# Performance work log

Hardware: AMD Instinct MI355X
Metric: run time of the kernel (lower is better)

Reference implementation:

```python
import jax
import jax.numpy as jnp
from jax import lax

D_MODEL = 1024
BATCH = 8
SEQ = 4096
DEPTH = 2

CTX_LEN = 256
GRID_W = 64
N_MOD = 6
RMS_EPS = 1e-6
NEG_INF = -1e30
D_POOL = D_MODEL // 2
POOL_WINDOWS = (2, 4, 8, 16)
D_POOL_GROUP = D_POOL // len(POOL_WINDOWS)
NA_HEAD_DIM = 64
D_NA = D_MODEL - D_POOL
NA_HEADS = D_NA // NA_HEAD_DIM
WIN_R = 8
WIN_C = 16
D_IN_EVEN = D_POOL + 3 * D_NA
RW_HEAD = 64
RW_HEADS = D_MODEL // RW_HEAD
DECAY_LORA = 64
AAA_LORA = 64
GATE_LORA = 128
GN_EPS = 64e-5
D_FF = 4 * D_MODEL


def rms_norm(x, g):
    xf = x.astype(jnp.float32)
    y = xf * lax.rsqrt(jnp.mean(xf * xf, axis=-1, keepdims=True) + RMS_EPS)
    return (y * g.astype(jnp.float32)).astype(x.dtype)


def modulate(h, shift, scale):
    return h * (1 + scale) + shift


def squared_relu_mlp(h, w1, w2):
    return jnp.square(jax.nn.relu(h @ w1)) @ w2


def split_heads(t, n_heads, head_dim):
    return t.reshape(t.shape[0], t.shape[1], n_heads, head_dim)


def pool_mixer(u, pool_w, pool_scale):
    L = u.shape[1]
    uf = u.astype(jnp.float32)
    cs = jnp.concatenate([jnp.zeros_like(uf[:, :1]), jnp.cumsum(uf, axis=1)], axis=1)
    t = jnp.arange(L)
    outs = []
    for gi, w in enumerate(POOL_WINDOWS):
        lo = jnp.clip(t - w // 2, 0, L)
        hi = jnp.clip(t + w // 2, 0, L)
        sl = slice(gi * D_POOL_GROUP, (gi + 1) * D_POOL_GROUP)
        csg = cs[..., sl]
        mean = (jnp.take(csg, hi, axis=1) - jnp.take(csg, lo, axis=1)) / (hi - lo).astype(jnp.float32)[None, :, None]
        outs.append((mean - uf[..., sl]).astype(u.dtype) @ pool_w[gi])
    return jnp.concatenate(outs, axis=-1) * pool_scale


def context_attention(q, k, v):
    B, L = q.shape[:2]
    s = jnp.einsum('bqhd,bkhd->bhqk', q, k).astype(jnp.float32) * (NA_HEAD_DIM ** -0.5)
    p = jax.nn.softmax(s, axis=-1).astype(v.dtype)
    return jnp.einsum('bhqk,bkhd->bqhd', p, v).reshape(B, L, D_NA)


def neighbourhood_attention(q, k, v, k_ctx, v_ctx, rpb):
    B, L = q.shape[:2]
    rows = L // GRID_W
    kr = min(WIN_R, rows)
    scale = NA_HEAD_DIM ** -0.5
    grid = lambda t: t.reshape(B, rows, GRID_W, NA_HEADS, NA_HEAD_DIM)
    qg, kg, vg = grid(q), grid(k), grid(v)
    col = jnp.arange(GRID_W)
    c_start = jnp.clip(col - WIN_C // 2, 0, GRID_W - WIN_C)
    col_ok = (col[None, :] >= c_start[:, None]) & (col[None, :] < c_start[:, None] + WIN_C)
    dc_idx = jnp.clip(col[None, :] - col[:, None], -(WIN_C - 1), WIN_C - 1) + WIN_C - 1
    rpb_c = rpb.astype(jnp.float32)[:, :, dc_idx]

    def row_block(args):
        q_row, r = args
        start = jnp.clip(r - kr // 2, 0, rows - kr)
        k_band = lax.dynamic_slice_in_dim(kg, start, kr, axis=1)
        v_band = lax.dynamic_slice_in_dim(vg, start, kr, axis=1)
        s_lat = jnp.einsum('bqhd,brkhd->bhqrk', q_row, k_band).astype(jnp.float32) * scale
        dr_idx = start + jnp.arange(kr) - r + WIN_R - 1
        bias = jnp.take(rpb_c, dr_idx, axis=1).transpose(0, 2, 1, 3)
        s_lat = jnp.where(col_ok[:, None, :], s_lat + bias, NEG_INF)
        s_ctx = jnp.einsum('bqhd,bchd->bhqc', q_row, k_ctx).astype(jnp.float32) * scale
        s = jnp.concatenate([s_lat.reshape(B, NA_HEADS, GRID_W, kr * GRID_W), s_ctx], axis=-1)
        p = jax.nn.softmax(s, axis=-1).astype(v.dtype)
        p_lat = p[..., :kr * GRID_W].reshape(B, NA_HEADS, GRID_W, kr, GRID_W)
        p_ctx = p[..., kr * GRID_W:]
        return (jnp.einsum('bhqrk,brkhd->bqhd', p_lat, v_band)
                + jnp.einsum('bhqc,bchd->bqhd', p_ctx, v_ctx))

    out = lax.map(row_block, (jnp.moveaxis(qg, 1, 0), jnp.arange(rows)))
    return jnp.moveaxis(out, 0, 1).reshape(B, L, D_NA)


def even_mixer(h, hc, w_in, w_out, pool_w, pool_scale, rpb, with_ctx):
    heads = lambda t: split_heads(t, NA_HEADS, NA_HEAD_DIM)
    u = h @ w_in
    q = heads(u[..., D_POOL:D_POOL + D_NA])
    k = heads(u[..., D_POOL + D_NA:D_POOL + 2 * D_NA])
    v = heads(u[..., D_POOL + 2 * D_NA:])
    if with_ctx:
        uc = hc @ w_in
        kv_c = uc[..., D_POOL + D_NA:]
    else:
        kv_c = hc @ w_in[:, D_POOL + D_NA:]
    k_c, v_c = heads(kv_c[..., :D_NA]), heads(kv_c[..., D_NA:])
    y = jnp.concatenate([pool_mixer(u[..., :D_POOL], pool_w, pool_scale),
                         neighbourhood_attention(q, k, v, k_c, v_c, rpb)], axis=-1) @ w_out
    if with_ctx:
        yc = jnp.concatenate([pool_mixer(uc[..., :D_POOL], pool_w, pool_scale),
                              context_attention(heads(uc[..., D_POOL:D_POOL + D_NA]), k_c, v_c)], axis=-1) @ w_out
    else:
        yc = None
    return y, yc


def centred_shift(x):
    prev = jnp.pad(x[:, :-1], ((0, 0), (1, 0), (0, 0)))
    nxt = jnp.pad(x[:, 1:], ((0, 0), (0, 1), (0, 0)))
    return 0.5 * (prev + nxt) - x


def rwkv_features(h, mu, wr, wk, wv, w0, w1, w2, a0, a1, a2, g1, g2, k_k, k_a, with_rg):
    B, L, _ = h.shape
    heads = lambda t: split_heads(t, RW_HEADS, RW_HEAD).astype(jnp.float32)
    xx = centred_shift(h)
    mix = lambda j: h + xx * mu[j]
    xw, xk, xv, xa = mix(1), mix(2), mix(3), mix(4)
    k = xk @ wk
    v = heads(xv @ wv)
    kk = heads(k * k_k)
    kk = kk * lax.rsqrt(jnp.maximum(jnp.sum(kk * kk, axis=-1, keepdims=True), 1e-24))
    kh = heads(k)
    k_a_h = k_a.reshape(RW_HEADS, RW_HEAD).astype(jnp.float32)
    dirs = []
    for d in range(2):
        w_raw = heads(w0[d] + jnp.tanh(xw @ w1[d]) @ w2[d])
        decay = jnp.exp(-jnp.exp(-jax.nn.softplus(-w_raw) - 0.5))
        a = jax.nn.sigmoid(heads(a0[d] + (xa @ a1[d]) @ a2[d]))
        k_d = kh * (1 + (a - 1) * k_a_h)
        dirs.append((decay, k_d, a))
    if with_rg:
        r = heads(mix(0) @ wr)
        g = jax.nn.sigmoid(mix(5) @ g1) @ g2
    else:
        r, g = None, None
    return v, kk, dirs, r, g


def wkv_scan(s0, decay, k, v, kk, a, r, reverse):
    tm = lambda t: jnp.moveaxis(t.astype(jnp.float32), 1, 0)
    emit = r is not None
    xs = (tm(decay), tm(k), tm(v), tm(kk), tm(kk * a)) + ((tm(r),) if emit else ())

    def step(S, inp):
        w_t, k_t, v_t, kk_t, kka_t = inp[:5]
        S = (S * w_t[:, :, None, :]
             - jnp.einsum('bhij,bhj->bhi', S, kk_t)[..., None] * kka_t[:, :, None, :]
             + v_t[..., None] * k_t[:, :, None, :])
        y = jnp.einsum('bhij,bhj->bhi', S, inp[5]) if emit else None
        return S, y

    S, ys = lax.scan(step, s0, xs, reverse=reverse)
    return S, (jnp.moveaxis(ys, 0, 1) if emit else None)


def rwkv_readout(y, r, k_sum, v, g, r_k, ln_g, ln_b, wo, dtype):
    B, L = y.shape[:2]
    mean = jnp.mean(y, axis=-1, keepdims=True)
    var = jnp.mean(jnp.square(y - mean), axis=-1, keepdims=True)
    yn = ((y - mean) * lax.rsqrt(var + GN_EPS)).reshape(B, L, D_MODEL) * ln_g + ln_b
    bonus = (jnp.sum(r * k_sum * r_k.astype(jnp.float32), axis=-1, keepdims=True) * v).reshape(B, L, D_MODEL)
    return ((yn + bonus) * g).astype(dtype) @ wo


def odd_mixer(h, hc, mu, wr, wk, wv, wo, w0, w1, w2, a0, a1, a2, g1, g2, k_k, k_a, r_k, ln_g, ln_b, with_ctx):
    feat = lambda t, rg: rwkv_features(t, mu, wr, wk, wv, w0, w1, w2, a0, a1, a2, g1, g2, k_k, k_a, rg)
    v, kk, dirs, r, g = feat(h, True)
    v_c, kk_c, dirs_c, r_c, g_c = feat(hc, with_ctx)
    s0 = jnp.zeros((h.shape[0], RW_HEADS, RW_HEAD, RW_HEAD), jnp.float32)
    ys, ys_c = [], []
    for d, reverse in enumerate((False, True)):
        decay_c, k_dc, a_c = dirs_c[d]
        s_ctx, y_c = wkv_scan(s0, decay_c, k_dc, v_c, kk_c, a_c, r_c, reverse)
        decay, k_d, a = dirs[d]
        _, y_d = wkv_scan(s_ctx, decay, k_d, v, kk, a, r, reverse)
        ys.append(y_d)
        ys_c.append(y_c)
    y = rwkv_readout(ys[0] + ys[1], r, dirs[0][1] + dirs[1][1], v, g, r_k, ln_g, ln_b, wo, h.dtype)
    if with_ctx:
        yc = rwkv_readout(ys_c[0] + ys_c[1], r_c, dirs_c[0][1] + dirs_c[1][1], v_c, g_c, r_k, ln_g, ln_b, wo, hc.dtype)
    else:
        yc = None
    return y, yc


def setup_inputs(seed: int = 0) -> dict:
    key = jax.random.key(seed)
    ks = iter(jax.random.split(key, 40))
    n_even = (DEPTH + 1) // 2
    n_odd = DEPTH // 2
    D = D_MODEL
    nrm = lambda shape, s: jax.random.normal(next(ks), shape, jnp.float32) * s
    return {
        "x": nrm((BATCH, SEQ, D), 1.0),
        "c": nrm((BATCH, D), 1.0),
        "ctx": nrm((BATCH, CTX_LEN, D), 1.0),
        "c_ctx": nrm((D,), 1.0),
        "ada_w": nrm((DEPTH, D, N_MOD * D), 0.5 * D ** -0.5),
        "ada_b": nrm((DEPTH, N_MOD * D), 0.02),
        "norm_g": 1.0 + nrm((DEPTH, 4, D), 0.1),
        "mlp_w1": nrm((DEPTH, D, D_FF), D ** -0.5),
        "mlp_w2": nrm((DEPTH, D_FF, D), D_FF ** -0.5),
        "ev_w_in": nrm((n_even, D, D_IN_EVEN), D ** -0.5),
        "ev_w_out": nrm((n_even, D, D), D ** -0.5),
        "ev_pool_w": nrm((n_even, len(POOL_WINDOWS), D_POOL_GROUP, D_POOL_GROUP), D_POOL_GROUP ** -0.5),
        "ev_pool_scale": 1.0 + nrm((n_even, D_POOL), 0.1),
        "ev_rpb": nrm((n_even, NA_HEADS, 2 * WIN_R - 1, 2 * WIN_C - 1), 0.1),
        "rw_mu": jax.random.uniform(next(ks), (n_odd, 6, D), jnp.float32),
        "rw_wr": nrm((n_odd, D, D), D ** -0.5),
        "rw_wk": nrm((n_odd, D, D), D ** -0.5),
        "rw_wv": nrm((n_odd, D, D), D ** -0.5),
        "rw_wo": nrm((n_odd, D, D), D ** -0.5),
        "rw_w0": -2.0 + nrm((n_odd, 2, D), 0.5),
        "rw_w1": nrm((n_odd, 2, D, DECAY_LORA), D ** -0.5),
        "rw_w2": nrm((n_odd, 2, DECAY_LORA, D), 0.1 * DECAY_LORA ** -0.5),
        "rw_a0": nrm((n_odd, 2, D), 0.1),
        "rw_a1": nrm((n_odd, 2, D, AAA_LORA), D ** -0.5),
        "rw_a2": nrm((n_odd, 2, AAA_LORA, D), 0.1 * AAA_LORA ** -0.5),
        "rw_g1": nrm((n_odd, D, GATE_LORA), D ** -0.5),
        "rw_g2": nrm((n_odd, GATE_LORA, D), GATE_LORA ** -0.5),
        "rw_kk": 0.85 + nrm((n_odd, D), 0.05),
        "rw_ka": 1.0 + nrm((n_odd, D), 0.05),
        "rw_rk": nrm((n_odd, RW_HEADS, RW_HEAD), 0.1),
        "rw_lng": 1.0 + nrm((n_odd, D), 0.1),
        "rw_lnb": nrm((n_odd, D), 0.01),
    }


def reference(x, c, ctx, c_ctx, ada_w, ada_b, norm_g, mlp_w1, mlp_w2,
              ev_w_in, ev_w_out, ev_pool_w, ev_pool_scale, ev_rpb,
              rw_mu, rw_wr, rw_wk, rw_wv, rw_wo, rw_w0, rw_w1, rw_w2,
              rw_a0, rw_a1, rw_a2, rw_g1, rw_g2, rw_kk, rw_ka, rw_rk, rw_lng, rw_lnb):
# ... rest of the reference not shown
```

## Files before the change

kernel.hip:

```cpp
#include <hip/hip_runtime.h>
#include <hip/hip_cooperative_groups.h>
#include <cstdio>
namespace cg = cooperative_groups;

typedef _Float16 half_t;
typedef _Float16 h8 __attribute__((ext_vector_type(8)));
typedef _Float16 h4 __attribute__((ext_vector_type(4)));
typedef _Float16 h2 __attribute__((ext_vector_type(2)));
typedef float f4 __attribute__((ext_vector_type(4)));

#define RL 32768
#define RC 2048
#define RT 34816
#define MIB (1ull << 20)
#define OFF_WIN (0 * MIB)
#define OFF_WOUT (4 * MIB)
#define OFF_M1 (7 * MIB)
#define OFF_M2 (23 * MIB)
#define OFF_WR (39 * MIB)
#define OFF_WK (41 * MIB)
#define OFF_WV (43 * MIB)
#define OFF_WO (45 * MIB)
#define OFF_L1 (47 * MIB)
#define OFF_W2 (48 * MIB)
// ... 457 lines not shown
  }
}

__device__ __forceinline__ int p8_lds_byte(int r, int c) {
  const int st = (r >> 4) * 2 + (c >> 5), rr = r & 15, cc = c & 31, ob = rr * 64 + cc * 2;
  return st * 1024 + (ob ^ (((ob >> 9) & 1) << 5));
}
__device__ __forceinline__ void p8_stage_rc(int b, int& R, int& C) {
  const int st = b / 1024, sb = b % 1024, swz = sb ^ (((sb >> 9) & 1) << 5);
  R = (st >> 1) * 16 + swz / 64;
  C = (st & 1) * 32 + (swz % 64) / 2;
}
__device__ __forceinline__ void gemm_tile8(const GemmTile& g, char* smem) {
  constexpr int HT = 128 * 64;
  half_t* shm = (half_t*)smem;
  const int tid = tidx();
  const int wid = tid >> 6, lane = tid & 63, wr = wid >> 2, wc = wid & 3, fr = lane & 15, fq = lane >> 4;
  const half_t* A = g.A;
  const half_t* Bt = g.Bt;
  const int lda = g.lda, ldb = g.lda;
#define P8_SA(b, h) (shm + ((b) * 2 + (h)) * HT)
#define P8_SB(b, h) (shm + (4 + (b) * 2 + (h)) * HT)
  int sr0, sc0, sr1, sc1;
  p8_stage_rc(tid * 16, sr0, sc0);
  p8_stage_rc(tid * 16 + 8192, sr1, sc1);
  const int ao0 = sr0 * lda + sc0, ao1 = sr1 * lda + sc1;
#define bo0 ao0
#define bo1 ao1
#define P8_STAGE_A(Pp, br, kt)                                                                                   \
  {                                                                                                              \
    const half_t* gb_ = A + (size_t)(br) * lda + (size_t)(kt) * 64;                                              \
    __builtin_amdgcn_global_load_lds((const unsigned*)(gb_ + ao0), (unsigned*)((char*)(Pp) + tid * 16), 16, 0, 0);        \
    __builtin_amdgcn_global_load_lds((const unsigned*)(gb_ + ao1), (unsigned*)((char*)(Pp) + tid * 16 + 8192), 16, 0, 0); \
  }
#define P8_STAGE_B(Pp, br, kt)                                                                                   \
  {                                                                                                              \
    const half_t* gb_ = Bt + (size_t)(br) * ldb + (size_t)(kt) * 64;                                             \
    __builtin_amdgcn_global_load_lds((const unsigned*)(gb_ + bo0), (unsigned*)((char*)(Pp) + tid * 16), 16, 0, 0);        \
    __builtin_amdgcn_global_load_lds((const unsigned*)(gb_ + bo1), (unsigned*)((char*)(Pp) + tid * 16 + 8192), 16, 0, 0); \
  }
  const char* abase = smem + p8_lds_byte(wr * 64 + fr, fq * 8);
  const char* bbase = smem + 4 * HT * 2 + p8_lds_byte(wc * 32 + fr, fq * 8);
#define P8_LDA(dst, b, h)                                                                                        \
  _Pragma("unroll") for (int m = 0; m < 4; ++m) _Pragma("unroll") for (int k = 0; k < 2; ++k)                    \
      dst[m][k] = *(const h8*)(abase + ((b) * 2 + (h)) * (HT * 2) + (m * 2 + k) * 1024);
#define P8_LDB(dst, b, h)                                                                                        \
  _Pragma("unroll") for (int n = 0; n < 2; ++n) _Pragma("unroll") for (int k = 0; k < 2; ++k)                    \
      dst[n][k] = *(const h8*)(bbase + ((b) * 2 + (h)) * (HT * 2) + (n * 2 + k) * 1024);
#define P8_MMA(ai, bj, Af, Bf)                                                                                   \
  {                                                                                                              \
    __builtin_amdgcn_s_setprio(1);                                                                               \
    _Pragma("unroll") for (int m = 0; m < 4; ++m) _Pragma("unroll") for (int n = 0; n < 2; ++n)                  \
        _Pragma("unroll") for (int k = 0; k < 2; ++k)                                                            \
            acc[ai][bj][m][n] = __builtin_amdgcn_mfma_f32_16x16x32_f16(Bf[n][k], Af[m][k], acc[ai][bj][m][n], 0, 0, 0); \
    __builtin_amdgcn_s_setprio(0);                                                                               \
  }
#define P8_WAIT_V(n) asm volatile("s_waitcnt vmcnt(" #n ")" ::: "memory")
#define P8_WAIT_L(n) asm volatile("s_waitcnt lgkmcnt(" #n ")" ::: "memory")
#define P8_BAR __builtin_amdgcn_s_barrier()
#define P8_SCHED __builtin_amdgcn_sched_barrier(0)

  f4 acc[2][2][4][2];
#pragma unroll
  for (int i0 = 0; i0 < 2; ++i0)
#pragma unroll
    for (int i1 = 0; i1 < 2; ++i1)
#pragma unroll
      for (int i2 = 0; i2 < 4; ++i2)
#pragma unroll
        for (int i3 = 0; i3 < 2; ++i3) acc[i0][i1][i2][i3] = (f4){0.f, 0.f, 0.f, 0.f};
  h8 At[4][2], B0[2][2], B1[2][2];
  const int nt = g.K >> 6;
  P8_STAGE_B(P8_SB(0, 0), 0, 0); P8_STAGE_A(P8_SA(0, 0), 0, 0);
  P8_STAGE_B(P8_SB(0, 1), 128, 0); P8_STAGE_A(P8_SA(0, 1), 128, 0);
  if (wr == 1) P8_BAR;
  P8_WAIT_V(4); P8_BAR;
  P8_STAGE_B(P8_SB(1, 0), 0, 1); P8_STAGE_A(P8_SA(1, 0), 0, 1); P8_STAGE_B(P8_SB(1, 1), 128, 1);
  P8_WAIT_V(6); P8_BAR;
  for (int t = 0; t < nt - 2; t += 2) {
    P8_LDB(B0, 0, 0); P8_SCHED; P8_LDA(At, 0, 0); P8_STAGE_A(P8_SA(1, 1), 128, t + 1);
    P8_WAIT_L(8); P8_BAR; P8_WAIT_L(0); P8_MMA(0, 0, At, B0); P8_BAR; P8_SCHED;
    P8_LDB(B1, 0, 1); P8_STAGE_B(P8_SB(0, 0), 0, t + 2);
    P8_BAR; P8_WAIT_L(0); P8_MMA(0, 1, At, B1); P8_BAR;
    P8_LDA(At, 0, 1); P8_STAGE_A(P8_SA(0, 0), 0, t + 2);
    P8_BAR; P8_WAIT_L(0); P8_MMA(1, 0, At, B0); P8_BAR; P8_SCHED;
    P8_STAGE_B(P8_SB(0, 1), 128, t + 2);
    P8_WAIT_V(6); P8_BAR; P8_MMA(1, 1, At, B1); P8_BAR;
    P8_LDB(B0, 1, 0); P8_SCHED; P8_LDA(At, 1, 0); P8_STAGE_A(P8_SA(0, 1), 128, t + 2);
    P8_WAIT_L(8); P8_BAR; P8_WAIT_L(0); P8_MMA(0, 0, At, B0); P8_BAR; P8_SCHED;
    P8_LDB(B1, 1, 1); P8_STAGE_B(P8_SB(1, 0), 0, t + 3);
    P8_BAR; P8_WAIT_L(0); P8_MMA(0, 1, At, B1); P8_BAR;
    P8_LDA(At, 1, 1); P8_STAGE_A(P8_SA(1, 0), 0, t + 3);
    P8_BAR; P8_WAIT_L(0); P8_MMA(1, 0, At, B0); P8_BAR; P8_SCHED;
    P8_STAGE_B(P8_SB(1, 1), 128, t + 3);
    P8_WAIT_V(6); P8_BAR; P8_MMA(1, 1, At, B1); P8_BAR;
  }
  {
    P8_LDB(B0, 0, 0); P8_LDA(At, 0, 0); P8_STAGE_A(P8_SA(1, 1), 128, nt - 1);
    P8_BAR; P8_WAIT_L(0); P8_MMA(0, 0, At, B0); P8_BAR;
    P8_LDB(B1, 0, 1); P8_BAR; P8_WAIT_L(0); P8_MMA(0, 1, At, B1); P8_BAR;
    P8_LDA(At, 0, 1); P8_WAIT_V(4); P8_BAR; P8_WAIT_L(0); P8_MMA(1, 0, At, B0); P8_MMA(1, 1, At, B1); P8_BAR;
  }
  {
    P8_LDB(B0, 1, 0); P8_LDA(At, 1, 0); P8_WAIT_V(2); P8_BAR; P8_WAIT_L(0); P8_MMA(0, 0, At, B0); P8_BAR;
    P8_LDB(B1, 1, 1); P8_WAIT_V(0); P8_BAR; P8_WAIT_L(0); P8_MMA(0, 1, At, B1); P8_BAR;
    P8_LDA(At, 1, 1); P8_BAR; P8_WAIT_L(0); P8_MMA(1, 0, At, B0); P8_MMA(1, 1, At, B1); P8_BAR;
  }
  if (wr == 0) P8_BAR;
  asm volatile("" ::: "memory");
#pragma unroll
  for (int ai = 0; ai < 2; ++ai)
#pragma unroll
    for (int m = 0; m < 4; ++m) {
      const int row = ai * 128 + wr * 64 + m * 16 + fr;
#pragma unroll
      for (int bj = 0; bj < 2; ++bj)
#pragma unroll
        for (int n = 0; n < 2; ++n) {
          const int col = bj * 128 + wc * 32 + n * 16 + fq * 4;
          if (g.epi == 4) {
            half_t* vp = g.C + (size_t)(((row >> 6) * 8 + (col >> 6)) * 64 + (col & 63)) * 64 + (row & 63);
#pragma unroll
            for (int j = 0; j < 4; ++j) vp[j * 64] = (half_t)acc[ai][bj][m][n][j];
          } else {
            h4 o;
#pragma unroll
            for (int j = 0; j < 4; ++j) {
              float v = acc[ai][bj][m][n][j];
              if (g.epi == 1) { v = fmaxf(v, 0.f); v = v * v; }
              o[j] = (half_t)v;
            }
            *(h4*)(g.C + (size_t)row * g.ldc + col) = o;
          }
        }
    }
#undef bo0
#undef bo1
#undef P8_SA
#undef P8_SB
#undef P8_STAGE_A
#undef P8_STAGE_B
#undef P8_LDA
#undef P8_LDB
#undef P8_MMA
#undef P8_WAIT_V
#undef P8_WAIT_L
#undef P8_BAR
#undef P8_SCHED
}

__device__ __forceinline__ void gemm_phase(const P& p, const half_t* A, int lda, const half_t* Bt, int ldb, int K, half_t* C, int ldc,
                                           int epi, int nMt, int nNt, int feat, char* smem) {
  char* ws = (p.ws + opaque_zero());
  for (int t = bidx(); t < nMt * nNt; t += gridDim.x) {
    const int gsz = 16 * nNt, first = (t / gsz) * 16, gm = min(nMt - first, 16);
    const int mt = first + (t % gsz) % gm, nt = (t % gsz) / gm;
    GemmTile g;
    g.A = A + (size_t)mt * 256 * lda; g.A2 = nullptr; g.mu = nullptr; g.lda = lda;
    const int tw = (feat >= 2) ? 256 : 128;
    g.Bt = Bt + (size_t)nt * tw * ldb; g.ldb = ldb; g.K = K;
    g.C = C + (size_t)mt * 256 * ldc + nt * tw; g.ldc = ldc; g.epi = epi;
    if (feat == 2 && nt >= 6) {
      g.epi = 4;
      g.C = (half_t*)(ws + OFF_A1) + ((size_t)(mt * 4) * 8 + (nt - 6) * 4) * 4096;
    }
    if (feat == 1) {
      g.A2 = (const half_t*)(ws + OFF_A1) + (size_t)mt * 256 * 1024;
      const int grp = nt >> 3, sub = nt & 7;
      int mixi;
      if (grp < 3) {
        mixi = grp == 0 ? 0 : (grp == 1 ? 2 : 3);
        g.Bt = (const half_t*)(ws + (grp == 0 ? OFF_WR : (grp == 1 ? OFF_WK : OFF_WV))) + (size_t)sub * 128 * 1024;
        g.C = (half_t*)(ws + (grp == 0 ? OFF_RR : (grp == 1 ? OFF_KK : OFF_VV))) + (size_t)mt * 256 * 1024 + sub * 128;
      } else {
        mixi = sub == 0 ? 1 : (sub == 1 ? 4 : 5);
        g.Bt = (const half_t*)(ws + OFF_L1) + (size_t)sub * 128 * 1024;
        g.C = (half_t*)(ws + OFF_L) + (size_t)mt * 256 * 384 + sub * 128;
        g.ldc = 384;
        g.epi = sub == 0 ? 2 : (sub == 1 ? 0 : 3);
      }
      g.mu = p.rw_mu + mixi * 1024;
    }
    if (feat == 1) gemm_tile<true>(g, smem); else if (feat >= 2) gemm_tile8(g, smem); else gemm_tile3(g, smem);
  }
}

__device__ void xpose_seg(const float* src, int ldsrc, int K, int N, half_t* dst, int lddst, int koff, int& base,
                          char* smem) {
  float* ts = (float*)smem;
  const int tid = tidx(), G = gridDim.x;
  const int tkn = K >> 6, tnn = N >> 6, cnt = tkn * tnn;
  int t0 = ((int)bidx() - (base % G) + G) % G;
  for (int t = t0; t < cnt; t += G) {
    const int k0 = (t % tkn) * 64, n0 = (t / tkn) * 64;
#pragma unroll
    for (int i = 0; i < 2; ++i) {
      const int c = tid + 512 * i, r = c >> 4, c4 = (c & 15) * 4;
      const float4 v = *(const float4*)(src + (size_t)(k0 + r) * ldsrc + n0 + c4);
      float* d = ts + r * 65 + c4;
      d[0] = v.x; d[1] = v.y; d[2] = v.z; d[3] = v.w;
    }
    __syncthreads();
    {
      const int n = tid >> 3, kc = (tid & 7) * 8;
      h8 o;
#pragma unroll
      for (int i = 0; i < 8; ++i) o[i] = (half_t)ts[(kc + i) * 65 + n];
      *(h8*)(dst + (size_t)(n0 + n) * lddst + koff + k0 + kc) = o;
    }
    __syncthreads();
  }
  base += cnt;
}

__device__ void phase_prep(const P& p, char* smem) {
  const int tid = tidx();
  char* ws = (p.ws + opaque_zero());
  float* MOD = (float*)(ws + OFF_MOD);
  if (bidx() < 192 || gridDim.x < 256) {
    float* sl = (float*)smem;
    for (int i = tid; i < 9216; i += 512) {
      const int b = i >> 10, k = i & 1023;
      const float cv = b < 8 ? p.c[b * 1024 + k] : p.c_ctx[k];
      sl[i] = cv / (1.f + __expf(-cv));
    }
    __syncthreads();
    float* red = sl + 9216;
    for (int item = bidx(); item < 192; item += gridDim.x) {
      const int l = item / 96, n0 = (item % 96) * 64, cn = tid & 63, kq = tid >> 6;
      float acc[9];
#pragma unroll
      for (int b = 0; b < 9; ++b) acc[b] = 0.f;
      const float* wp = p.ada_w + (size_t)l * 1024 * 6144 + n0 + cn;
#pragma unroll 4
      for (int k = kq * 128; k < kq * 128 + 128; ++k) {
        const float wv = wp[(size_t)k * 6144];
#pragma unroll
        for (int b = 0; b < 9; ++b) acc[b] += sl[b * 1024 + k] * wv;
      }
#pragma unroll
      for (int b = 0; b < 9; ++b) red[(kq * 9 + b) * 64 + cn] = acc[b];
      __syncthreads();
      for (int i = tid; i < 576; i += 512) {
        const int b = i >> 6, c = i & 63;
        float s = 0.f;
#pragma unroll
        for (int q = 0; q < 8; ++q) s += red[(q * 9 + b) * 64 + c];
        MOD[(size_t)(l * 9 + b) * 6144 + n0 + c] = s + p.ada_b[l * 6144 + n0 + c];
      }
      __syncthreads();
    }
  }
  for (int it = bidx(); it < 256; it += gridDim.x) {
    if (it < 192) continue;
    const int fi = it - 192, gi = fi >> 4, n0 = (fi & 15) * 64, n = tid & 63, ig = tid >> 6;
    float acc[16];
#pragma unroll
    for (int i = 0; i < 16; ++i) acc[i] = 0.f;
    for (int j = 0; j < 128; ++j) {
      const float wv = p.ev_w_out[(size_t)(gi * 128 + j) * 1024 + n0 + n] * p.ev_pool_scale[gi * 128 + j];
      const float* pw = p.ev_pool_w + ((size_t)gi * 128 + ig * 16) * 128 + j;
#pragma unroll
      for (int i = 0; i < 16; ++i) acc[i] += pw[i * 128] * wv;
    }
    h8 o0, o1;
#pragma unroll
    for (int i = 0; i < 8; ++i) { o0[i] = (half_t)acc[i]; o1[i] = (half_t)acc[8 + i]; }
    half_t* d = (half_t*)(ws + OFF_WOUT) + (size_t)(n0 + n) * 1024 + gi * 128 + ig * 16;
    *(h8*)d = o0;
    *(h8*)(d + 8) = o1;
  }
  __syncthreads();
  int base = 0;
  xpose_seg(p.ev_w_in, 2048, 1024, 2048, (half_t*)(ws + OFF_WIN), 1024, 0, base, smem);
  xpose_seg(p.ev_w_out + 512 * 1024, 1024, 512, 1024, (half_t*)(ws + OFF_WOUT), 1024, 512, base, smem);
  for (int l = 0; l < 2; ++l) {
    xpose_seg(p.mlp_w1 + (size_t)l * 1024 * 4096, 4096, 1024, 4096, (half_t*)(ws + OFF_M1 + l * 8 * MIB), 1024, 0, base, smem);
    xpose_seg(p.mlp_w2 + (size_t)l * 1024 * 4096, 1024, 4096, 1024, (half_t*)(ws + OFF_M2 + l * 8 * MIB), 4096, 0, base, smem);
  }
  xpose_seg(p.rw_wr, 1024, 1024, 1024, (half_t*)(ws + OFF_WR), 1024, 0, base, smem);
  xpose_seg(p.rw_wk, 1024, 1024, 1024, (half_t*)(ws + OFF_WK), 1024, 0, base, smem);
  xpose_seg(p.rw_wv, 1024, 1024, 1024, (half_t*)(ws + OFF_WV), 1024, 0, base, smem);
  xpose_seg(p.rw_wo, 1024, 1024, 1024, (half_t*)(ws + OFF_WO), 1024, 0, base, smem);
  for (int d = 0; d < 2; ++d) {
    xpose_seg(p.rw_w1 + (size_t)d * 1024 * 64, 64, 1024, 64, (half_t*)(ws + OFF_L1) + (size_t)(d * 64) * 1024, 1024, 0, base, smem);
    xpose_seg(p.rw_a1 + (size_t)d * 1024 * 64, 64, 1024, 64, (half_t*)(ws + OFF_L1) + (size_t)(128 + d * 64) * 1024, 1024, 0, base, smem);
    xpose_seg(p.rw_w2 + (size_t)d * 64 * 1024, 1024, 64, 1024, (half_t*)(ws + OFF_W2) + (size_t)d * 1024 * 64, 64, 0, base, smem);
    xpose_seg(p.rw_a2 + (size_t)d * 64 * 1024, 1024, 64, 1024, (half_t*)(ws + OFF_A2) + (size_t)d * 1024 * 64, 64, 0, base, smem);
  }
  xpose_seg(p.rw_g1, 128, 1024, 128, (half_t*)(ws + OFF_L1) + (size_t)256 * 1024, 1024, 0, base, smem);
  xpose_seg(p.rw_g2, 1024, 128, 1024, (half_t*)(ws + OFF_G2), 128, 0, base, smem);
}

__device__ void phase_rowwise(const P& p, int mode) {
  const int lane = tidx() & 63;
  const int gw = bidx() * 8 + (tidx() >> 6), nw = gridDim.x * 8;
  char* ws = (p.ws + opaque_zero());
  const float* MOD = (const float*)(ws + OFF_MOD);
  float* XC = (float*)(ws + OFF_XC);
  half_t* H = (half_t*)(ws + OFF_A0);
  const half_t* Y = (const half_t*)(ws + OFF_A1);
  const int nrows = (mode >= 3) ? RL : RT;
  const int per = (nrows + nw - 1) / nw;
  const int r0 = gw * per, r1 = min(r0 + per, nrows);
  if (r0 >= r1) return;
  const bool hasY = mode != 0, hasH = mode != 4;
  const float EPS = opaque_f(1e-6f);
  const int lyr = (mode <= 1) ? 0 : ((mode == 2) ? 0 : 1);
// ... 242 lines not shown
#pragma unroll
  for (int dt = 0; dt < 4; ++dt) {
    h4 ov;
#pragma unroll
    for (int j = 0; j < 4; ++j) ov[j] = (half_t)(o[dt][j] * inv);
    *(h4*)(Z + (size_t)qrow * 1024 + 512 + h * 64 + dt * 16 + lq * 4) = ov;
  }
}

template <int HW>
__device__ __forceinline__ void pool_rows(const float (&pre)[4][25], int tl0, int L, half_t* zp) {
#pragma unroll
  for (int r = 0; r < 8; ++r) {
    const int tl = tl0 + r;
    const int lo = max(tl - HW, 0), hi = min(tl + HW, L);
    const float inv = 1.f / (float)(hi - lo);
    h4 o;
#pragma unroll
    for (int c = 0; c < 4; ++c) {
      const float sum = pre[c][8 + r + HW] - pre[c][8 + r - HW];
      const float cur = pre[c][8 + r + 1] - pre[c][8 + r];
      o[c] = (half_t)(sum * inv - cur);
    }
    *(h4*)(zp + (size_t)r * 1024) = o;
  }
}

__device__ void pool_item(const P& p, int item) {
  const half_t* U = (const half_t*)((p.ws + opaque_zero()) + OFF_U);
  half_t* Z = (half_t*)((p.ws + opaque_zero()) + OFF_Z);
  const int tid = tidx();
  const int c4 = (tid & 127) * 4, gi = c4 >> 7;
  const int row0 = item * 32 + (tid >> 7) * 8;
  int s0, L;
  if (row0 < RL) { s0 = row0 & ~4095; L = 4096; } else { s0 = RL + ((row0 - RL) & ~255); L = 256; }
  const int tl0 = row0 - s0;
  float pre[4][25];
#pragma unroll
  for (int c = 0; c < 4; ++c) pre[c][0] = 0.f;
#pragma unroll
  for (int i = 0; i < 24; ++i) {
    const int tl = tl0 - 8 + i;
    h4 v;
    v[0] = (half_t)0.f; v[1] = (half_t)0.f; v[2] = (half_t)0.f; v[3] = (half_t)0.f;
    if (tl >= 0 && tl < L) v = *(const h4*)(U + (size_t)(s0 + tl) * 2048 + c4);
#pragma unroll
    for (int c = 0; c < 4; ++c) pre[c][i + 1] = (float)v[c];
  }
#pragma unroll
  for (int i = 0; i < 24; ++i)
#pragma unroll
    for (int c = 0; c < 4; ++c) pre[c][i + 1] += pre[c][i];
  half_t* zp = Z + (size_t)row0 * 1024 + c4;
  if (gi == 0) pool_rows<1>(pre, tl0, L, zp);
  else if (gi == 1) pool_rows<2>(pre, tl0, L, zp);
  else if (gi == 2) pool_rows<4>(pre, tl0, L, zp);
  else pool_rows<8>(pre, tl0, L, zp);
}

__device__ void phase_shift(const P& p) {
  const half_t* H = (const half_t*)((p.ws + opaque_zero()) + OFF_A0);
  half_t* XX = (half_t*)((p.ws + opaque_zero()) + OFF_A1);
  const size_t total = (size_t)RT * 128;
  for (size_t idx = (size_t)bidx() * 512 + tidx(); idx < total; idx += (size_t)gridDim.x * 512) {
    const int row = (int)(idx >> 7), c = (int)(idx & 127) * 8;
    bool st, en;
    if (row < RL) { st = (row & 4095) == 0; en = (row & 4095) == 4095; }
    else { st = ((row - RL) & 255) == 0; en = ((row - RL) & 255) == 255; }
    const h8 cur = *(const h8*)(H + (size_t)row * 1024 + c);
    h8 pv, nx;
#pragma unroll
    for (int i = 0; i < 8; ++i) { pv[i] = (half_t)0.f; nx[i] = (half_t)0.f; }
    if (!st) pv = *(const h8*)(H + (size_t)(row - 1) * 1024 + c);
    if (!en) nx = *(const h8*)(H + (size_t)(row + 1) * 1024 + c);
    h8 o;
#pragma unroll
    for (int i = 0; i < 8; ++i) o[i] = (half_t)(0.5f * ((float)pv[i] + (float)nx[i]) - (float)cur[i]);
    *(h8*)(XX + (size_t)row * 1024 + c) = o;
  }
}

#define CS_BYTES 13312
#define CS_G 0
#define CS_R 2304
#define CS_AT 4608
#define CS_BT 6656
#define CS_VT 8704
#define CS_M 10752
#define CS_BM 11264
#define CS_CM 11776
#define CS_DM 12288
#define CS_PREF 12800
#define CS_PEND 13056
#define SCR_BASE 106496
#define SCR_BYTES 5632

__device__ void scan_item(const P& p, int item, char* smem) {
  const int tid = tidx(), lane = tid & 63, w = tid >> 6, lr = lane & 15, lq = lane >> 4;
  const int b = item >> 5, h = (item >> 1) & 15, dir = item & 1;
  char* ws = (p.ws + opaque_zero());
  const half_t* RRp = (const half_t*)(ws + OFF_RR);
  const half_t* KKp = (const half_t*)(ws + OFF_KK);
  const half_t* VVp = (const half_t*)(ws + OFF_VV);
  const half_t* Lp = (const half_t*)(ws + OFF_L);
  half_t* Yd = (half_t*)(ws + (dir ? OFF_A1 : OFF_A0));
  float* BN = (float*)(ws + OFF_BN) + (size_t)dir * RL * 16;

  auto grow = [&](int pp) -> int {
    if (pp < 256) return RL + b * 256 + (dir ? 255 - pp : pp);
    const int t = pp - 256;
    return b * 4096 + (dir ? 4095 - t : t);
  };

  auto prep = [&](int c) {
    char* cs = smem + w * CS_BYTES;
    half_t* G_ = (half_t*)(cs + CS_G);
    half_t* R_ = (half_t*)(cs + CS_R);
    half_t* AT = (half_t*)(cs + CS_AT);
    half_t* BT = (half_t*)(cs + CS_BT);
    half_t* VT = (half_t*)(cs + CS_VT);
    half_t* Mm = (half_t*)(cs + CS_M);
    half_t* Bm = (half_t*)(cs + CS_BM);
    half_t* Cm = (half_t*)(cs + CS_CM);
    half_t* Dm = (half_t*)(cs + CS_DM);
    float* Pref = (float*)(cs + CS_PREF);
    float* Pend = (float*)(cs + CS_PEND);
    char* scr = smem + SCR_BASE + w * SCR_BYTES;
    half_t* A_ = (half_t*)scr;
    half_t* B_ = (half_t*)(scr + 2304);
    float* Am = (float*)(scr + 4608);
    const bool lat = c >= 16;
    const int p0 = c * 16;
    const int rowA = grow(p0 + lr);
    const half_t* lp = Lp + (size_t)rowA * 384 + dir * 64 + lq * 8;
    const h8 aw0 = *(const h8*)(lp), aw1 = *(const h8*)(lp + 32);
    const h8 aa0 = *(const h8*)(lp + 128), aa1 = *(const h8*)(lp + 160);
    float ss[4], bp[4];
    int rows[4];
#pragma unroll
    for (int j = 0; j < 4; ++j) { ss[j] = 0.f; bp[j] = 0.f; rows[j] = grow(p0 + lq * 4 + j); }
#pragma unroll 1
    for (int nt = 0; nt < 4; ++nt) {
      const int ch = h * 64 + nt * 16 + lr;
      const float kkc = p.rw_kk[ch];
#pragma unroll
      for (int j = 0; j < 4; ++j) {
        const float k = (float)KKp[(size_t)rows[j] * 1024 + ch];
        ss[j] += (k * kkc) * (k * kkc);
      }
    }
    float inv[4];
#pragma unroll
    for (int j = 0; j < 4; ++j) inv[j] = rsqrtf(fmaxf(red16(ss[j]), 1e-24f));
    h8 n_bw0, n_bw1, n_ba0, n_ba1;
    float n_w0c, n_a0c, n_kkc, n_kac, n_rkc;
    h4 n_k, n_v, n_r;
#define P2_LOAD(nt_)                                                                                            \
    {                                                                                                           \
      const int ch_ = h * 64 + (nt_) * 16 + lr;                                                                 \
      const half_t* w2p = (const half_t*)(ws + OFF_W2) + (size_t)dir * 65536 + (size_t)ch_ * 64 + lq * 8;      \
      const half_t* a2p = (const half_t*)(ws + OFF_A2) + (size_t)dir * 65536 + (size_t)ch_ * 64 + lq * 8;      \
      n_bw0 = *(const h8*)(w2p); n_bw1 = *(const h8*)(w2p + 32);                                                \
      n_ba0 = *(const h8*)(a2p); n_ba1 = *(const h8*)(a2p + 32);                                                \
      n_w0c = p.rw_w0[dir * 1024 + ch_]; n_a0c = p.rw_a0[dir * 1024 + ch_];                                     \
      n_kkc = p.rw_kk[ch_]; n_kac = p.rw_ka[ch_]; n_rkc = p.rw_rk[ch_];                                         \
      _Pragma("unroll") for (int j = 0; j < 4; ++j) {                                                           \
        const size_t gi_ = (size_t)rows[j] * 1024 + ch_;                                                        \
        n_k[j] = KKp[gi_]; n_v[j] = VVp[gi_]; n_r[j] = RRp[gi_];                                                \
      }                                                                                                         \
    }
    P2_LOAD(0);
#pragma unroll 1
    for (int nt = 0; nt < 4; ++nt) {
      const h8 bw0 = n_bw0, bw1 = n_bw1, ba0 = n_ba0, ba1 = n_ba1;
      const float w0c = n_w0c, a0c = n_a0c, kkc = n_kkc, kac = n_kac, rkc = n_rkc;
      const h4 c_k = n_k, c_v = n_v, c_r = n_r;
      if (nt + 1 < 4) P2_LOAD(nt + 1);
      f4 cwv = (f4){0.f, 0.f, 0.f, 0.f}, cav = (f4){0.f, 0.f, 0.f, 0.f};
      cwv = __builtin_amdgcn_mfma_f32_16x16x32_f16(aw0, bw0, cwv, 0, 0, 0);
      cwv = __builtin_amdgcn_mfma_f32_16x16x32_f16(aw1, bw1, cwv, 0, 0, 0);
      cav = __builtin_amdgcn_mfma_f32_16x16x32_f16(aa0, ba0, cav, 0, 0, 0);
      cav = __builtin_amdgcn_mfma_f32_16x16x32_f16(aa1, ba1, cav, 0, 0, 0);
      h4 vq;
      float ev[4], avv[4], rv[4], kv[4];
#pragma unroll
      for (int j = 0; j < 4; ++j) {
        kv[j] = (float)c_k[j];
        vq[j] = c_v[j];
        rv[j] = lat ? (float)c_r[j] : 0.f;
        ev[j] = 0.60653066f * sigm(cwv[j] + w0c);
        avv[j] = sigm(cav[j] + a0c);
        bp[j] += rv[j] * kv[j] * rkc * (dir == 0 ? (2.f - 2.f * kac + kac * avv[j]) : kac * avv[j]);
      }
      *(h4*)(VT + (nt * 16 + lr) * 16 + lq * 4) = vq;
      float cum[4];
      cum[0] = ev[0];
      cum[1] = cum[0] + ev[1];
      cum[2] = cum[1] + ev[2];
      cum[3] = cum[2] + ev[3];
      const float t1 = bperm(cum[3], (lane - 16) & 63), t2 = bperm(cum[3], (lane - 32) & 63), t3 = bperm(cum[3], (lane - 48) & 63);
      const float off = (lq >= 1 ? t1 : 0.f) + (lq >= 2 ? t2 : 0.f) + (lq >= 3 ? t3 : 0.f);
#pragma unroll
      for (int j = 0; j < 4; ++j) cum[j] += off;
      const float ref = bperm(cum[3], 16 + lr);
      const float end = bperm(cum[3], 48 + lr);
      if (lq == 0) {
        Pref[nt * 16 + lr] = __expf(-ref);
        Pend[nt * 16 + lr] = __expf(-(end - ref));
      }
      h4 aq, bq;
#pragma unroll
      for (int j = 0; j < 4; ++j) {
        const float d = cum[j] - ref;
        const float E1 = __expf(d), E2 = __expf(-d), E3 = __expf(ev[j] - d);
        const float k = kv[j];
        const float kk = k * kkc * inv[j];
        const float kd = k * (1.f + (avv[j] - 1.f) * kac);
        const half_t ga = (half_t)(kk * E3);
        const half_t ro = (half_t)(rv[j] * E2);
        const half_t al = (half_t)(kk * avv[j] * E1);
        const half_t be = (half_t)(kd * E1);
        const int o = (lq * 4 + j) * 72 + nt * 16 + lr;
        G_[o] = ga; R_[o] = ro; A_[o] = al; B_[o] = be;
        aq[j] = al; bq[j] = be;
      }
      *(h4*)(AT + (nt * 16 + lr) * 16 + lq * 4) = aq;
      *(h4*)(BT + (nt * 16 + lr) * 16 + lq * 4) = bq;
    }
#undef P2_LOAD
#pragma unroll
    for (int j = 0; j < 4; ++j) {
      const float bpr = red16(bp[j]);
      if (lat && lr == 0) BN[(size_t)rows[j] * 16 + h] = bpr;
    }
    asm volatile("s_waitcnt lgkmcnt(0)" ::: "memory");
    f4 am = (f4){0.f, 0.f, 0.f, 0.f}, bm = am, cm = am, dm = am;
#pragma unroll
    for (int ks = 0; ks < 2; ++ks) {
      const h8 fa = *(const h8*)(A_ + lr * 72 + ks * 32 + lq * 8);
      const h8 fb = *(const h8*)(B_ + lr * 72 + ks * 32 + lq * 8);
      const h8 fg = *(const h8*)(G_ + lr * 72 + ks * 32 + lq * 8);
      const h8 fr = *(const h8*)(R_ + lr * 72 + ks * 32 + lq * 8);
      am = __builtin_amdgcn_mfma_f32_16x16x32_f16(fa, fg, am, 0, 0, 0);
      bm = __builtin_amdgcn_mfma_f32_16x16x32_f16(fb, fg, bm, 0, 0, 0);
      cm = __builtin_amdgcn_mfma_f32_16x16x32_f16(fa, fr, cm, 0, 0, 0);
      dm = __builtin_amdgcn_mfma_f32_16x16x32_f16(fb, fr, dm, 0, 0, 0);
    }
    h4 bmh, cmh, dmh;
#pragma unroll
    for (int j = 0; j < 4; ++j) {
      const int u = lq * 4 + j;
      am[j] = u < lr ? am[j] : 0.f;
      bmh[j] = (half_t)(u < lr ? bm[j] : 0.f);
      cmh[j] = (half_t)(u <= lr ? cm[j] : 0.f);
      dmh[j] = (half_t)(u <= lr ? dm[j] : 0.f);
    }
    *(h4*)(Bm + lr * 16 + lq * 4) = bmh;
    *(h4*)(Cm + lr * 16 + lq * 4) = cmh;
    *(h4*)(Dm + lr * 16 + lq * 4) = dmh;
    *(f4*)(Am + lr * 16 + lq * 4) = am;
    asm volatile("s_waitcnt lgkmcnt(0)" ::: "memory");
    float m[16];
#pragma unroll
    for (int t = 0; t < 16; ++t) {
      float acc = (t == lr) ? 1.f : 0.f;
#pragma unroll
      for (int u4 = 0; u4 < 4; ++u4) {
        if (u4 * 4 < t) {
          const f4 rw = *(const f4*)(Am + t * 16 + u4 * 4);
#pragma unroll
          for (int k = 0; k < 4; ++k)
            if (u4 * 4 + k < t) acc -= rw[k] * m[u4 * 4 + k];
        }
      }
      m[t] = acc;
    }
    if (lq == 0) {
#pragma unroll
      for (int t = 0; t < 16; ++t) Mm[t * 16 + lr] = (half_t)m[t];
    }
  };

  f4 Sacc[4];
#pragma unroll
  for (int jt = 0; jt < 4; ++jt) Sacc[jt] = (f4){0.f, 0.f, 0.f, 0.f};

  for (int sc = 0; sc < 34; ++sc) {
    prep(sc * 8 + w);
    __syncthreads();
    if (w < 4) {
      for (int cc = 0; cc < 8; ++cc) {
        const int c = sc * 8 + cc;
        const char* cs = smem + cc * CS_BYTES;
        const half_t* G_ = (const half_t*)(cs + CS_G);
        const half_t* R_ = (const half_t*)(cs + CS_R);
        const half_t* AT = (const half_t*)(cs + CS_AT);
        const half_t* BT = (const half_t*)(cs + CS_BT);
        const half_t* VT = (const half_t*)(cs + CS_VT);
        const half_t* Mm = (const half_t*)(cs + CS_M);
        const half_t* Bm = (const half_t*)(cs + CS_BM);
        const half_t* Cm = (const half_t*)(cs + CS_CM);
        const half_t* Dm = (const half_t*)(cs + CS_DM);
        const float* Pref = (const float*)(cs + CS_PREF);
        const float* Pend = (const float*)(cs + CS_PEND);
#pragma unroll
        for (int jt = 0; jt < 4; ++jt) Sacc[jt] = Sacc[jt] * *(const f4*)(Pref + jt * 16 + lq * 4);
        h8 bS[2];
#pragma unroll
        for (int ks = 0; ks < 2; ++ks)
#pragma unroll
          for (int k = 0; k < 4; ++k) {
            bS[ks][k] = (half_t)Sacc[2 * ks][k];
            bS[ks][4 + k] = (half_t)Sacc[2 * ks + 1][k];
          }
        const h4 vt = *(const h4*)(VT + (16 * w + lr) * 16 + lq * 4);
        f4 rhs = (f4){0.f, 0.f, 0.f, 0.f};
#pragma unroll
        for (int ks = 0; ks < 2; ++ks) {
          const h4 g0 = *(const h4*)(G_ + lr * 72 + (2 * ks) * 16 + lq * 4);
          const h4 g1 = *(const h4*)(G_ + lr * 72 + (2 * ks + 1) * 16 + lq * 4);
          h8 gf;
          gf[0] = g0[0]; gf[1] = g0[1]; gf[2] = g0[2]; gf[3] = g0[3];
          gf[4] = g1[0]; gf[5] = g1[1]; gf[6] = g1[2]; gf[7] = g1[3];
          rhs = __builtin_amdgcn_mfma_f32_16x16x32_f16(gf, bS[ks], rhs, 0, 0, 0);
        }
        {
          f4 r16 = (f4){0.f, 0.f, 0.f, 0.f};
          r16 = __builtin_amdgcn_mfma_f32_16x16x16f16(*(const h4*)(Bm + lr * 16 + lq * 4), vt, r16, 0, 0, 0);
          rhs = rhs + r16;
        }
        h4 rh;
#pragma unroll
        for (int k = 0; k < 4; ++k) rh[k] = (half_t)rhs[k];
        f4 av = (f4){0.f, 0.f, 0.f, 0.f};
        av = __builtin_amdgcn_mfma_f32_16x16x16f16(*(const h4*)(Mm + lr * 16 + lq * 4), rh, av, 0, 0, 0);
        h4 na;
#pragma unroll
        for (int k = 0; k < 4; ++k) na[k] = (half_t)(-av[k]);
        if (c >= 16) {
          f4 y = (f4){0.f, 0.f, 0.f, 0.f};
#pragma unroll
          for (int ks = 0; ks < 2; ++ks) {
            const h4 g0 = *(const h4*)(R_ + lr * 72 + (2 * ks) * 16 + lq * 4);
            const h4 g1 = *(const h4*)(R_ + lr * 72 + (2 * ks + 1) * 16 + lq * 4);
            h8 gf;
            gf[0] = g0[0]; gf[1] = g0[1]; gf[2] = g0[2]; gf[3] = g0[3];
            gf[4] = g1[0]; gf[5] = g1[1]; gf[6] = g1[2]; gf[7] = g1[3];
            y = __builtin_amdgcn_mfma_f32_16x16x32_f16(gf, bS[ks], y, 0, 0, 0);
          }
          f4 y16 = (f4){0.f, 0.f, 0.f, 0.f};
          y16 = __builtin_amdgcn_mfma_f32_16x16x16f16(*(const h4*)(Cm + lr * 16 + lq * 4), na, y16, 0, 0, 0);
          y16 = __builtin_amdgcn_mfma_f32_16x16x16f16(*(const h4*)(Dm + lr * 16 + lq * 4), vt, y16, 0, 0, 0);
          y = y + y16;
#pragma unroll
          for (int k = 0; k < 4; ++k) {
            const int row = grow(c * 16 + lq * 4 + k);
            Yd[(size_t)row * 1024 + h * 64 + 16 * w + lr] = (half_t)y[k];
          }
        }
#pragma unroll
        for (int jt = 0; jt < 4; ++jt) {
          Sacc[jt] = __builtin_amdgcn_mfma_f32_16x16x16f16(*(const h4*)(AT + (jt * 16 + lr) * 16 + lq * 4), na, Sacc[jt], 0, 0, 0);
          Sacc[jt] = __builtin_amdgcn_mfma_f32_16x16x16f16(*(const h4*)(BT + (jt * 16 + lr) * 16 + lq * 4), vt, Sacc[jt], 0, 0, 0);
          Sacc[jt] = Sacc[jt] * *(const f4*)(Pend + jt * 16 + lq * 4);
        }
      }
    }
    __syncthreads();
  }
}

__device__ void phase_readout(const P& p) {
  const int lane = tidx() & 63;
  const int gw = bidx() * 8 + (tidx() >> 6), stride = gridDim.x * 8;
  char* ws = (p.ws + opaque_zero());
  const half_t* Y0 = (const half_t*)(ws + OFF_A0);
  const half_t* Y1 = (const half_t*)(ws + OFF_A1);
  const half_t* VVp = (const half_t*)(ws + OFF_VV);
  const half_t* Gp = (const half_t*)(ws + OFF_G);
  const float* BN0 = (const float*)(ws + OFF_BN);
  const float* BN1 = BN0 + (size_t)RL * 16;
  half_t* Z1 = (half_t*)(ws + OFF_Z1);
// ... 114 lines not shown
```

Before: 4.113 ms.

## Remap GEMM tiles per XCD with narrower grouping; drop RWKV load prefetch

The GEMM tile scheduler now permutes tile indices so consecutive tiles land on blocks sharing an XCD (when the grid is a multiple of 8). It also shrinks the M-group swizzle from 16 to 8 row tiles, aiming at better L2 reuse of A/B tiles within each XCD's private cache. Separately, the RWKV phase-2 loop drops its software prefetch of next-iteration weights and K/V/R values and loads them in-iteration instead. That lowers register pressure but exposes load latency.

```diff
diff --git a/kernel.hip b/kernel.hip
--- a/kernel.hip
+++ b/kernel.hip
@@ -633,8 +633,12 @@
 __device__ __forceinline__ void gemm_phase(const P& p, const half_t* A, int lda, const half_t* Bt, int ldb, int K, half_t* C, int ldc,
                                            int epi, int nMt, int nNt, int feat, char* smem) {
   char* ws = (p.ws + opaque_zero());
-  for (int t = bidx(); t < nMt * nNt; t += gridDim.x) {
-    const int gsz = 16 * nNt, first = (t / gsz) * 16, gm = min(nMt - first, 16);
+  const int total = nMt * nNt, G = gridDim.x, per_xcd = G >> 3;
+  for (int t0 = bidx(); t0 < total + G; t0 += G) {
+    const int rnd = t0 / G, bb = t0 - rnd * G;
+    const int t = ((G & 7) == 0) ? rnd * G + (bb & 7) * per_xcd + (bb >> 3) : t0;
+    if (t >= total) continue;
+    const int gsz = 8 * nNt, first = (t / gsz) * 8, gm = min(nMt - first, 8);
     const int mt = first + (t % gsz) % gm, nt = (t % gsz) / gm;
     GemmTile g;
     g.A = A + (size_t)mt * 256 * lda; g.A2 = nullptr; g.mu = nullptr; g.lda = lda;
@@ -1183,30 +1187,15 @@
     float inv[4];
 #pragma unroll
     for (int j = 0; j < 4; ++j) inv[j] = rsqrtf(fmaxf(red16(ss[j]), 1e-24f));
-    h8 n_bw0, n_bw1, n_ba0, n_ba1;
-    float n_w0c, n_a0c, n_kkc, n_kac, n_rkc;
-    h4 n_k, n_v, n_r;
-#define P2_LOAD(nt_)                                                                                            \
-    {                                                                                                           \
-      const int ch_ = h * 64 + (nt_) * 16 + lr;                                                                 \
-      const half_t* w2p = (const half_t*)(ws + OFF_W2) + (size_t)dir * 65536 + (size_t)ch_ * 64 + lq * 8;      \
-      const half_t* a2p = (const half_t*)(ws + OFF_A2) + (size_t)dir * 65536 + (size_t)ch_ * 64 + lq * 8;      \
-      n_bw0 = *(const h8*)(w2p); n_bw1 = *(const h8*)(w2p + 32);                                                \
-      n_ba0 = *(const h8*)(a2p); n_ba1 = *(const h8*)(a2p + 32);                                                \
-      n_w0c = p.rw_w0[dir * 1024 + ch_]; n_a0c = p.rw_a0[dir * 1024 + ch_];                                     \
-      n_kkc = p.rw_kk[ch_]; n_kac = p.rw_ka[ch_]; n_rkc = p.rw_rk[ch_];                                         \
-      _Pragma("unroll") for (int j = 0; j < 4; ++j) {                                                           \
-        const size_t gi_ = (size_t)rows[j] * 1024 + ch_;                                                        \
-        n_k[j] = KKp[gi_]; n_v[j] = VVp[gi_]; n_r[j] = RRp[gi_];                                                \
-      }                                                                                                         \
-    }
-    P2_LOAD(0);
 #pragma unroll 1
     for (int nt = 0; nt < 4; ++nt) {
-      const h8 bw0 = n_bw0, bw1 = n_bw1, ba0 = n_ba0, ba1 = n_ba1;
-      const float w0c = n_w0c, a0c = n_a0c, kkc = n_kkc, kac = n_kac, rkc = n_rkc;
-      const h4 c_k = n_k, c_v = n_v, c_r = n_r;
-      if (nt + 1 < 4) P2_LOAD(nt + 1);
+      const int ch = h * 64 + nt * 16 + lr;
+      const half_t* w2p = (const half_t*)(ws + OFF_W2) + (size_t)dir * 65536 + (size_t)ch * 64 + lq * 8;
+      const half_t* a2p = (const half_t*)(ws + OFF_A2) + (size_t)dir * 65536 + (size_t)ch * 64 + lq * 8;
+      const h8 bw0 = *(const h8*)(w2p), bw1 = *(const h8*)(w2p + 32);
+      const h8 ba0 = *(const h8*)(a2p), ba1 = *(const h8*)(a2p + 32);
+      const float w0c = p.rw_w0[dir * 1024 + ch], a0c = p.rw_a0[dir * 1024 + ch];
+      const float kkc = p.rw_kk[ch], kac = p.rw_ka[ch], rkc = p.rw_rk[ch];
       f4 cwv = (f4){0.f, 0.f, 0.f, 0.f}, cav = (f4){0.f, 0.f, 0.f, 0.f};
       cwv = __builtin_amdgcn_mfma_f32_16x16x32_f16(aw0, bw0, cwv, 0, 0, 0);
       cwv = __builtin_amdgcn_mfma_f32_16x16x32_f16(aw1, bw1, cwv, 0, 0, 0);
@@ -1216,9 +1205,10 @@
       float ev[4], avv[4], rv[4], kv[4];
 #pragma unroll
       for (int j = 0; j < 4; ++j) {
-        kv[j] = (float)c_k[j];
-        vq[j] = c_v[j];
-        rv[j] = lat ? (float)c_r[j] : 0.f;
+        const size_t gi = (size_t)rows[j] * 1024 + ch;
+        kv[j] = (float)KKp[gi];
+        vq[j] = VVp[gi];
+        rv[j] = lat ? (float)RRp[gi] : 0.f;
         ev[j] = 0.60653066f * sigm(cwv[j] + w0c);
         avv[j] = sigm(cav[j] + a0c);
         bp[j] += rv[j] * kv[j] * rkc * (dir == 0 ? (2.f - 2.f * kac + kac * avv[j]) : kac * avv[j]);
@@ -1258,7 +1248,6 @@
       *(h4*)(AT + (nt * 16 + lr) * 16 + lq * 4) = aq;
       *(h4*)(BT + (nt * 16 + lr) * 16 + lq * 4) = bq;
     }
-#undef P2_LOAD
 #pragma unroll
     for (int j = 0; j < 4; ++j) {
       const float bpr = red16(bp[j]);
```

New measurement: 4.074 ms. Within noise of the previous version (-0.9%).
